# Performance work log

Hardware: AMD Instinct MI355X
Metric: run time of the kernel (lower is better)

Reference implementation:

```python
"""Hybrid decoder trunk: DEPTH layers with parallel head groups (Hymba-style).

Each layer (pre-RMSNorm, plain residual adds):
  x = x + 1/2 * SwiGLU_1(RMSNorm(x))                      # macaron half-step FFN
  h = RMSNorm(x); p = h @ w_in                            # one combined input projection
  p columns -> [MLA | sliding-window GQA + sinks | FoX] head groups
  x = x + concat(o_mla, o_swa, o_fox) @ w_out             # one output projection
  x = x + 1/2 * SwiGLU_2(RMSNorm(x))                      # macaron half-step FFN
Final RMSNorm.

Inputs:  x (BATCH, SEQ, D_MODEL) float32, positions (BATCH, SEQ) int32,
         per-layer parameters stacked along a leading DEPTH axis.
Output:  (BATCH, SEQ, D_MODEL).
"""
import jax, jax.numpy as jnp
from jax import lax
import numpy as np

D_MODEL = 2048
BATCH = 2
SEQ = 8192
DEPTH = 2

RMS_EPS = 1e-6
ROPE_THETA = 10000.0
D_FF = 5632
Q_BLOCK = 128

MLA_HEADS = 8
MLA_Q_LORA = 512
MLA_KV_LORA = 256
MLA_NOPE_DIM = 128
MLA_ROPE_DIM = 64
MLA_V_DIM = 128

SWA_HEADS = 8
SWA_KV_HEADS = 2
SWA_HEAD_DIM = 64
WINDOW = 128

FOX_HEADS = 8
FOX_HEAD_DIM = 64

IN_SPLITS = [
    MLA_Q_LORA,
    MLA_KV_LORA,
    MLA_ROPE_DIM,
    SWA_HEADS * SWA_HEAD_DIM,
    SWA_KV_HEADS * SWA_HEAD_DIM,
    SWA_KV_HEADS * SWA_HEAD_DIM,
    FOX_HEADS * FOX_HEAD_DIM,
    FOX_HEADS * FOX_HEAD_DIM,
    FOX_HEADS * FOX_HEAD_DIM,
    FOX_HEADS,
]
IN_COLS = int(sum(IN_SPLITS))
IN_OFFSETS = [int(o) for o in np.cumsum(IN_SPLITS)[:-1]]
MIX_WIDTH = MLA_HEADS * MLA_V_DIM + SWA_HEADS * SWA_HEAD_DIM + FOX_HEADS * FOX_HEAD_DIM


def rmsnorm(x, g):
    x32 = x.astype(jnp.float32)
    y = x32 * lax.rsqrt(jnp.mean(x32 * x32, axis=-1, keepdims=True) + RMS_EPS)
    return (y * g.astype(jnp.float32)).astype(x.dtype)


def swiglu(h, w_gate, w_up, w_down):
    return (jax.nn.silu(h @ w_gate) * (h @ w_up)) @ w_down


def rope_tables(positions, dim):
    inv_freq = ROPE_THETA ** (-jnp.arange(0, dim, 2, dtype=jnp.float32) / dim)
    ang = positions.astype(jnp.float32)[..., None] * inv_freq
    return jnp.cos(ang), jnp.sin(ang)


def apply_rope(x, cos, sin):
    half = x.shape[-1] // 2
    x1, x2 = x[..., :half], x[..., half:]
    c, s = cos[:, :, None, :], sin[:, :, None, :]
    return jnp.concatenate([x1 * c - x2 * s, x2 * c + x1 * s], axis=-1).astype(x.dtype)


def causal_block_attention(q, k, v, scale, log_f_cum=None):
    """Dense causal softmax attention swept over 128-query blocks.
    q, k: (B, S, H, dq); v: (B, S, H, dv); log_f_cum: optional (B, S, H)
    cumulative log forget gates; adds c[t] - c[s] to logit[t, s] (FoX).
    Returns (B, S, H, dv)."""
    B, S, H, dq = q.shape
    dv = v.shape[-1]
    n = S // Q_BLOCK
    qb = q.reshape(B, n, Q_BLOCK, H, dq).transpose(1, 0, 2, 3, 4)
    key_pos = jnp.arange(S)
    idx = jnp.arange(n)

    def scores_for(i, qi):
        s = jnp.einsum('bqhd,bkhd->bhqk', qi, k).astype(jnp.float32) * scale
        q_pos = i * Q_BLOCK + jnp.arange(Q_BLOCK)
        return s, key_pos[None, :] <= q_pos[:, None]

    def finish(s, mask):
        s = jnp.where(mask[None, None], s, -jnp.inf)
        p = jax.nn.softmax(s, axis=-1).astype(v.dtype)
        return jnp.einsum('bhqk,bkhd->bqhd', p, v)

    if log_f_cum is None:
        def step(args):
            i, qi = args
            s, mask = scores_for(i, qi)
            return finish(s, mask)
        out = lax.map(step, (idx, qb))
    else:
        c_all = log_f_cum.transpose(0, 2, 1)
        cb = log_f_cum.reshape(B, n, Q_BLOCK, H).transpose(1, 0, 3, 2)

        def step(args):
            i, qi, ci = args
            s, mask = scores_for(i, qi)
            s = s + (ci[..., :, None] - c_all[:, :, None, :])
            return finish(s, mask)
        out = lax.map(step, (idx, qb, cb))
    return out.transpose(1, 0, 2, 3, 4).reshape(B, S, H, dv)


def sliding_window_sink_attention(q, k, v, sinks):
    """Causal sliding-window GQA (window WINDOW incl. self) with per-head sink
    logits in the softmax denominator, computed on banded blocks: each block of
    WINDOW queries sees its own block and the previous one.
    q: (B, S, H, d); k, v: (B, S, Hkv, d); sinks: (H,). Returns (B, S, H*d)."""
    B, S, H, d = q.shape
    Hkv = k.shape[2]
    G = H // Hkv
    n = S // WINDOW
    qb = q.reshape(B, n, WINDOW, Hkv, G, d)
    pad = jnp.zeros((B, WINDOW, Hkv, d), k.dtype)
    kp = jnp.concatenate([pad, k], axis=1).reshape(B, n + 1, WINDOW, Hkv, d)
    vp = jnp.concatenate([pad.astype(v.dtype), v], axis=1).reshape(B, n + 1, WINDOW, Hkv, d)
    kw = jnp.concatenate([kp[:, :-1], kp[:, 1:]], axis=2)
    vw = jnp.concatenate([vp[:, :-1], vp[:, 1:]], axis=2)
    s = jnp.einsum('bnqhgd,bnkhd->bnhgqk', qb, kw).astype(jnp.float32) * (d ** -0.5)
    blk = jnp.arange(n)[:, None, None]
    q_pos = blk * WINDOW + jnp.arange(WINDOW)[None, :, None]
    k_pos = (blk - 1) * WINDOW + jnp.arange(2 * WINDOW)[None, None, :]
    mask = (k_pos <= q_pos) & (k_pos > q_pos - WINDOW) & (k_pos >= 0)
    s = jnp.where(mask[None, :, None, None], s, -jnp.inf)
    sink = jnp.broadcast_to(sinks.astype(jnp.float32).reshape(Hkv, G)[None, None, :, :, None, None],
                            s.shape[:-1] + (1,))
    p = jax.nn.softmax(jnp.concatenate([s, sink], axis=-1), axis=-1)[..., :-1]
    o = jnp.einsum('bnhgqk,bnkhd->bnqhgd', p.astype(v.dtype), vw)
    return o.reshape(B, S, H * d)


def hybrid_mixer(h, cos_m, sin_m, cos_s, sin_s, w_in, q_norm, w_q_b, kv_norm, w_kv_b,
                 sinks, forget_bias, w_out):
    B, S, _ = h.shape
    proj = h @ w_in
    (c_q, c_kv, k_rope, q_s, k_s, v_s, q_f, k_f, v_f, f_logit) = jnp.split(proj, IN_OFFSETS, axis=-1)

    q = (rmsnorm(c_q, q_norm) @ w_q_b).reshape(B, S, MLA_HEADS, MLA_NOPE_DIM + MLA_ROPE_DIM)
    q_nope, q_pe = q[..., :MLA_NOPE_DIM], apply_rope(q[..., MLA_NOPE_DIM:], cos_m, sin_m)
    kv = (rmsnorm(c_kv, kv_norm) @ w_kv_b).reshape(B, S, MLA_HEADS, MLA_NOPE_DIM + MLA_V_DIM)
    k_nope, v_m = kv[..., :MLA_NOPE_DIM], kv[..., MLA_NOPE_DIM:]
    k_pe = apply_rope(k_rope[:, :, None, :], cos_m, sin_m)
    q_m = jnp.concatenate([q_nope, q_pe], axis=-1)
    k_m = jnp.concatenate([k_nope, jnp.broadcast_to(k_pe, (B, S, MLA_HEADS, MLA_ROPE_DIM))], axis=-1)
    o_mla = causal_block_attention(q_m, k_m, v_m, (MLA_NOPE_DIM + MLA_ROPE_DIM) ** -0.5)

    q_s = apply_rope(q_s.reshape(B, S, SWA_HEADS, SWA_HEAD_DIM), cos_s, sin_s)
    k_s = apply_rope(k_s.reshape(B, S, SWA_KV_HEADS, SWA_HEAD_DIM), cos_s, sin_s)
    v_s = v_s.reshape(B, S, SWA_KV_HEADS, SWA_HEAD_DIM)
    o_swa = sliding_window_sink_attention(q_s, k_s, v_s, sinks)

    log_f = jax.nn.log_sigmoid(f_logit.astype(jnp.float32) + forget_bias.astype(jnp.float32))
    c = jnp.cumsum(log_f, axis=1)
    o_fox = causal_block_attention(q_f.reshape(B, S, FOX_HEADS, FOX_HEAD_DIM),
                                   k_f.reshape(B, S, FOX_HEADS, FOX_HEAD_DIM),
                                   v_f.reshape(B, S, FOX_HEADS, FOX_HEAD_DIM),
                                   FOX_HEAD_DIM ** -0.5, c)

    mixed = jnp.concatenate([o_mla.reshape(B, S, -1), o_swa, o_fox.reshape(B, S, -1)], axis=-1)
    return mixed @ w_out


def setup_inputs(seed: int = 0) -> dict:
    key = jax.random.key(seed)
    ks = jax.random.split(key, 24)
    f32 = jnp.float32

    def w(k, fan_in, fan_out):
        return jax.random.normal(k, (DEPTH, fan_in, fan_out), f32) * fan_in ** -0.5

    def gain(k, dim):
        return 1.0 + 0.1 * jax.random.normal(k, (DEPTH, dim), f32)

    return {
        "x": jax.random.normal(ks[0], (BATCH, SEQ, D_MODEL), f32),
        "positions": jnp.broadcast_to(jnp.arange(SEQ, dtype=jnp.int32), (BATCH, SEQ)),
        "ffn1_norm": gain(ks[1], D_MODEL),
        "ffn1_w_gate": w(ks[2], D_MODEL, D_FF),
        "ffn1_w_up": w(ks[3], D_MODEL, D_FF),
        "ffn1_w_down": w(ks[4], D_FF, D_MODEL),
        "mix_norm": gain(ks[5], D_MODEL),
        "w_in": w(ks[6], D_MODEL, IN_COLS),
        "mla_q_norm": gain(ks[7], MLA_Q_LORA),
        "mla_w_q_b": w(ks[8], MLA_Q_LORA, MLA_HEADS * (MLA_NOPE_DIM + MLA_ROPE_DIM)),
        "mla_kv_norm": gain(ks[9], MLA_KV_LORA),
        "mla_w_kv_b": w(ks[10], MLA_KV_LORA, MLA_HEADS * (MLA_NOPE_DIM + MLA_V_DIM)),
        "swa_sinks": 0.5 * jax.random.normal(ks[11], (DEPTH, SWA_HEADS), f32),
        "fox_forget_bias": 0.1 * jax.random.normal(ks[12], (DEPTH, FOX_HEADS), f32),
        "w_out": w(ks[13], MIX_WIDTH, D_MODEL),
        "ffn2_norm": gain(ks[14], D_MODEL),
        "ffn2_w_gate": w(ks[15], D_MODEL, D_FF),
        "ffn2_w_up": w(ks[16], D_MODEL, D_FF),
        "ffn2_w_down": w(ks[17], D_FF, D_MODEL),
        "final_norm": 1.0 + 0.1 * jax.random.normal(ks[18], (D_MODEL,), f32),
    }


def reference(x, positions, ffn1_norm, ffn1_w_gate, ffn1_w_up, ffn1_w_down, mix_norm, w_in,
              mla_q_norm, mla_w_q_b, mla_kv_norm, mla_w_kv_b, swa_sinks, fox_forget_bias, w_out,
              ffn2_norm, ffn2_w_gate, ffn2_w_up, ffn2_w_down, final_norm):
    cos_m, sin_m = rope_tables(positions, MLA_ROPE_DIM)
    cos_s, sin_s = rope_tables(positions, SWA_HEAD_DIM)
    for l in range(DEPTH):
        x = x + 0.5 * swiglu(rmsnorm(x, ffn1_norm[l]), ffn1_w_gate[l], ffn1_w_up[l], ffn1_w_down[l])
        x = x + hybrid_mixer(rmsnorm(x, mix_norm[l]), cos_m, sin_m, cos_s, sin_s, w_in[l],
                             mla_q_norm[l], mla_w_q_b[l], mla_kv_norm[l], mla_w_kv_b[l],
                             swa_sinks[l], fox_forget_bias[l], w_out[l])
        x = x + 0.5 * swiglu(rmsnorm(x, ffn2_norm[l]), ffn2_w_gate[l], ffn2_w_up[l], ffn2_w_down[l])
    return rmsnorm(x, final_norm)
```

## Files before the change

kernel.hip:

```cpp
#include <hip/hip_runtime.h>
#include <hip/hip_cooperative_groups.h>
#include <cstdio>
#include <cstdint>
#include <cmath>
namespace cg = cooperative_groups;
namespace pg8 {
#define PG8_LAS __attribute__((address_space(3)))
typedef unsigned short bf16_t;
typedef short bf16x8 __attribute__((ext_vector_type(8)));
typedef float f32x4 __attribute__((ext_vector_type(4)));
typedef unsigned u32x4 __attribute__((ext_vector_type(4)));
constexpr int BM = 256, BK = 64, HALF = 128, HTB = HALF * BK * 2  , STAGE_BYTES = 8 * HTB, NXCD = 8, WGM = 8;

__host__ __device__ __forceinline__ int lds_byte(int r, int c) { const int st = (r >> 4) * 2 + (c >> 5), rr = r & 15, cc = c & 31, ob = rr * 64 + cc * 2; return st * 1024 + (ob ^ (((ob >> 9) & 1) << 5)); }
__host__ __device__ __forceinline__ void stage_rc(int b, int& R, int& C) { const int st = b / 1024, sb = b % 1024, swz = sb ^ (((sb >> 9) & 1) << 5); R = (st >> 1) * 16 + swz / 64; C = (st & 1) * 32 + (swz % 64) / 2; }
__host__ __device__ __forceinline__ int perm32(int rho) { const int n = rho >> 4, i = rho & 15; return 8 * (i >> 2) + 4 * n + (i & 3); }

struct Unit { int pm, pn; };
struct Gemm { const bf16_t* A; const bf16_t* Bt; int M, N, K; int atiled; };

struct StaticOrder {
    int nM, nN, nwg, G, c;
    __host__ __device__ void init(int M, int N, int G_, int c_) { nM = M / BM; nN = N / BM; nwg = nM * nN; G = G_; c = c_; }
    __host__ __device__ bool next(int i, Unit& u) const {
// ... 312 lines not shown
        const float rs = rsqrtf(((sv[0] + sv[1]) + (sv[2] + sv[3])) * (1.0f / 256) + RMS_EPS);
        *(u32x4*)(dst + (size_t)r * 1024 + (2 * hp) * 128 + c8) = pack8(acc[ai][0][m][0], acc[ai][0][m][1], rs);
        *(u32x4*)(dst + (size_t)r * 1024 + (2 * hp + 1) * 128 + c8) = pack8(acc[ai][1][m][0], acc[ai][1][m][1], rs);
        asm volatile("" ::: "memory");
    }
}
enum { EPI_SWIGLU = 0, EPI_RESID = 1, EPI_WIN = 2, EPI_QB = 3, EPI_KVB = 4 };
struct EpiAny {
    static constexpr bool PERM = true, AFTER_DRAIN = false;
    int kind; unsigned char* ws_; const float* base; float* out; float alpha; const float* fbias; LAS float* tbl; int pn_off;
    __device__ __forceinline__ void prefetch(const Unit& u, int idx, int tid) const {
        if (kind == EPI_SWIGLU || kind == EPI_WIN) {
#pragma unroll
            for (int pass = 0; pass < 2; ++pass) {
                const int row = pass * 128 + (tid >> 2), qtr = tid & 3;
                const f32x4* p = (const f32x4*)((const float*)(ws_ + WS_SS) + (size_t)(u.pm * 256 + row) * 32 + qtr * 8);
                const f32x4 sv = p[0] + p[1];
                float s = (sv[0] + sv[1]) + (sv[2] + sv[3]); s += __shfl_xor(s, 1); s += __shfl_xor(s, 2);
                if (qtr == 0) tbl[(idx & 1) * 256 + row] = rsqrtf(s * (1.0f / DM) + RMS_EPS);
                asm volatile("" ::: "memory");
            }
        }
    }
    __device__ __forceinline__ void operator()(const f32x4 (&acc)[2][2][4][2], const Unit& u, int wr, int wc, int fr, int fq, int ui) const {
        const LAS float* t = tbl + (ui & 1) * 256;
#define EPI_WS() unsigned char* ws = ws_; asm volatile("" : "+s"(ws))
        switch (kind) {
        case EPI_SWIGLU: { EPI_WS(); epi_swiglu((bf16_t*)(ws + WS_U + U_HID), t, acc, u, wr, wc, fr, fq); } break;
        case EPI_RESID: { EPI_WS(); epi_resid((bf16_t*)(ws + WS_XB), (float*)(ws + WS_SS), alpha, acc, u, wr, wc, fr, fq); } break;
        case EPI_WIN: { EPI_WS(); epi_win(MixBufs{ws + WS_U}, t, (const f32x2*)(ws + WS_ROPE), fbias, pn_off, acc, u, wr, wc, fr, fq); } break;
        case EPI_QB: { EPI_WS(); epi_qb(MixBufs{ws + WS_U}, (const f32x2*)(ws + WS_ROPE), acc, u, wr, wc, fr, fq); } break;
        default: { EPI_WS(); epi_kvb(MixBufs{ws + WS_U}, acc, u, wr, wc, fr, fq); } break;
        }
    }
};

enum { MAP_ID = 0, MAP_GU = 1, MAP_WIN = 2, MAP_QB = 3, MAP_KVB = 4 };
__device__ __forceinline__ int colmap(int kind, int r, int& which) {
    which = 0;
    const int tile = r >> 8, bj = (r >> 7) & 1, j = r & 127, wc = j >> 5, dd = j & 31;
    switch (kind) {
    case MAP_ID: return r;
    case MAP_GU: which = bj; return tile * 128 + j;
    case MAP_WIN:
        if (tile < 2) return r;
        if (tile == 2) return 512 + (r - 512);
        if (tile < 5) return 832 + ((tile - 3) * 4 + wc) * 64 + bj * 32 + dd;
        if (tile == 5) return wc < 2 ? 1344 + wc * 64 + bj * 32 + dd : 1472 + bj * 64 + (wc - 2) * 32 + dd;
        if (tile == 12) { if (bj == 0) return j < 32 ? 768 + j : (j < 40 ? 3136 + (j - 32) : -1); return j < 32 ? 768 + 32 + j : -1; }
        if (tile < 8) return 1600 + (r - 6 * 256);
        if (tile < 10) return 2112 + (r - 8 * 256);
        return 2624 + (r - 10 * 256);
    case MAP_QB:
        if (tile < 4) return (2 * tile + bj) * 192 + j;
        return ((tile - 4) * 4 + wc) * 192 + 128 + bj * 32 + dd;
    default:
        if (tile < 4) return (2 * tile + bj) * 256 + j;
        return (2 * (tile - 4) + bj) * 256 + 128 + j;
    }
}
struct TrJob { const float* W0; const float* W1; const float* gain; bf16_t* WT; int K, Nsrc, Ndst, kind; };
__device__ __forceinline__ void tr_item(const TrJob& J, LAS float* scr, int item, int lane) {
    const int nblk = J.Ndst / 64, kb = item / nblk, nb = item % nblk, k0 = 64 * kb, n0 = 64 * nb;
    const int n4 = (lane & 15) * 4, krow = lane >> 4;
    int which; const int sc = colmap(J.kind, n0 + n4, which);
    const float* W = J.W0 + (J.W1 ? (long long)which * (J.W1 - J.W0) : 0ll);
    f32x4 v[16];
#pragma unroll
    for (int i = 0; i < 16; ++i) v[i] = sc >= 0 ? *(const f32x4*)(W + (size_t)(k0 + 4 * i + krow) * J.Nsrc + sc) : (f32x4){0.f, 0.f, 0.f, 0.f};
    if (J.gain) {
#pragma unroll
        for (int i = 0; i < 16; ++i) v[i] *= J.gain[k0 + 4 * i + krow];
    }
#pragma unroll
    for (int i = 0; i < 16; ++i) { LAS float* d = scr + (4 * i + krow) * 65 + n4; d[0] = v[i][0]; d[1] = v[i][1]; d[2] = v[i][2]; d[3] = v[i][3]; }
    asm volatile("s_waitcnt lgkmcnt(0)" ::: "memory");
    const int c = lane & 7;
#pragma unroll
    for (int j = 0; j < 8; ++j) { const int n = (lane >> 3) + 8 * j; const LAS float* p = scr + (8 * c) * 65 + n;
        u32x4 o; o[0] = pk2(p[0 * 65], p[1 * 65]); o[1] = pk2(p[2 * 65], p[3 * 65]); o[2] = pk2(p[4 * 65], p[5 * 65]); o[3] = pk2(p[6 * 65], p[7 * 65]);
        *(u32x4*)(J.WT + ((size_t)((n0 + n) >> 8) * (J.K / 64) + kb) * 16384 + ((n0 + n) & 255) * 64 + 8 * c) = o; }
    asm volatile("s_waitcnt lgkmcnt(0)" ::: "memory");
}
__device__ const unsigned long long ROPE_F[32] = {2935890503282001226ull, 2201607287645322120ull, 1650972556229361476ull, 1238054759683200494ull, 928410095122917244ull, 696209354218470131ull, 522083363211519329ull, 391507290861131643ull, 293589050328200123ull, 220160728764532212ull, 165097255622936148ull, 123805475968320049ull, 92841009512291724ull, 69620935421847013ull, 52208336321151933ull, 39150729086113164ull, 29358905032820012ull, 22016072876453221ull, 16509725562293615ull, 12380547596832005ull, 9284100951229172ull, 6962093542184701ull, 5220833632115193ull, 3915072908611316ull, 2935890503282001ull, 2201607287645322ull, 1650972556229361ull, 1238054759683200ull, 928410095122917ull, 696209354218470ull, 522083363211519ull, 391507290861132ull};
constexpr int CTL_BAR_WORD = 1024;
#define XB_TMO      128
#define XB_XCNT(j)  (256  + 64 * (j))
#define XB_XSUB(j)  (1280 + 64 * (j))
#define XB_XGEN(j)  (2304 + 64 * (j))
#define XB_TOP      3328
#define XB_TOPGEN   3392
#define XCD_BAR_WORDS 3456
#define XB_SPIN_CAP (1u << 18)

__device__ __forceinline__ unsigned xb_ld(unsigned* p)              { return __hip_atomic_load(p, __ATOMIC_RELAXED, __HIP_MEMORY_SCOPE_AGENT); }
__device__ __forceinline__ unsigned xb_add(unsigned* p, unsigned v) { return __hip_atomic_fetch_add(p, v, __ATOMIC_RELAXED, __HIP_MEMORY_SCOPE_AGENT); }
__device__ __forceinline__ unsigned xb_xcc_id() { return (unsigned)__builtin_amdgcn_s_getreg((3 << 11) | 20) & 0xFu; }
#define XB_SPIN(cond, bar) do { unsigned _sp = 0; while (cond) { __builtin_amdgcn_s_sleep(1); \
    if ((++_sp & 255u) == 0u) { if (xb_ld(&(bar)[XB_TMO])) break; if (_sp > XB_SPIN_CAP) { atomicAdd(&(bar)[XB_TMO], 1u); break; } } } } while (0)

struct XcdBarrier {
    unsigned* bar; unsigned x;
    volatile LAS unsigned* st;
};

__device__ __forceinline__ XcdBarrier xcd_barrier_post(unsigned* bar, volatile LAS unsigned* st) {
    XcdBarrier b; b.bar = bar; b.x = xb_xcc_id(); b.st = st;
    if (threadIdx.x == 0) (void)xb_add(&bar[XB_XCNT(b.x)], 1u);
    return b;
}
__device__ __forceinline__ void xcd_barrier_complete(unsigned* bar, unsigned x, unsigned& nloc, unsigned& nx) {
    const unsigned G = gridDim.x * gridDim.y * gridDim.z;
    unsigned sum, cnt, mine, sp = 0u;
    for (;;) {
        sum = 0u; cnt = 0u; mine = 0u;
#pragma unroll
        for (unsigned j = 0; j < 16; ++j) { const unsigned c = xb_ld(&bar[XB_XCNT(j)]); sum += c; cnt += (c > 0u) ? 1u : 0u; mine = (j == x) ? c : mine; }
        if (sum == G) break;
        __builtin_amdgcn_s_sleep(1);
        if ((++sp & 255u) == 0u) { if (xb_ld(&bar[XB_TMO])) break; if (sp > XB_SPIN_CAP) { atomicAdd(&bar[XB_TMO], 1u); break; } }
    }
    nloc = mine > 0u ? mine : 1u; nx = cnt > 0u ? cnt : 1u;
}

__device__ __forceinline__ void xcd_barrier(const XcdBarrier& b) {
    asm volatile("s_waitcnt vmcnt(0)" ::: "memory");
    __syncthreads();
    if (threadIdx.x == 0) {
        unsigned* bar = b.bar;
        __builtin_amdgcn_s_waitcnt(0);
        unsigned nloc = b.st[0], nx = b.st[1];
        if (nloc == 0u) { xcd_barrier_complete(bar, b.x, nloc, nx); b.st[0] = nloc; b.st[1] = nx; }
        const unsigned old = xb_add(&bar[XB_XSUB(b.x)], 1u);
        const unsigned gen = old / nloc;
        if (old + 1u == (gen + 1u) * nloc) {
            __builtin_amdgcn_fence(__ATOMIC_RELEASE, "agent");
            asm volatile("s_waitcnt vmcnt(0)" ::: "memory");
            const unsigned og = xb_add(&bar[XB_TOP], 1u);
            const unsigned tg = og / nx;
            if (og + 1u == (tg + 1u) * nx) xb_add(&bar[XB_TOPGEN], 1u);
            else XB_SPIN(xb_ld(&bar[XB_TOPGEN]) == tg, bar);
            __builtin_amdgcn_fence(__ATOMIC_ACQUIRE, "agent");
            xb_add(&bar[XB_XGEN(b.x)], 1u);
            asm volatile("s_waitcnt vmcnt(0)" ::: "memory");
        } else {
            XB_SPIN(xb_ld(&bar[XB_XGEN(b.x)]) == gen, bar);
            __builtin_amdgcn_fence(__ATOMIC_ACQUIRE, "agent");
            asm volatile("s_waitcnt vmcnt(0)" ::: "memory");
        }
    }
    __syncthreads();
}

constexpr int CTL_WORDS = CTL_BAR_WORD + XCD_BAR_WORDS;
struct Args { const float* in[20]; float* out; unsigned char* ws; int ph_lo, ph_hi; };

typedef const Args __attribute__((address_space(4)))* KArgsP;
#ifndef DEFER_L1
#define DEFER_L1 1
#endif
__device__ __forceinline__ TrJob make_job(KArgsP a, unsigned char* ws, int l, int j) {
    unsigned char* wl = ws + WS_W + (size_t)l * LAYER_W;
    const int i0 = j == 0 ? 3 : j == 1 ? 5 : j == 2 ? 7 : j == 3 ? 9 : j == 4 ? 11 : j == 5 ? 14 : j == 6 ? 16 : 18;
    const int ig = j == 0 ? 2 : j == 2 ? 6 : j == 3 ? 8 : j == 4 ? 10 : j == 6 ? 15 : -1;
    const int K = (j == 1 || j == 7) ? DFF : j == 3 ? 512 : j == 4 ? 256 : DM;
    const int Nsrc = (j == 0 || j == 6) ? DFF : j == 2 ? NIN_SRC : j == 3 ? 1536 : DM;
    const int Ndst = (j == 0 || j == 6) ? NGU : j == 2 ? NIN : j == 3 ? 1536 : DM;
    const int kind = (j == 0 || j == 6) ? MAP_GU : j == 2 ? MAP_WIN : j == 3 ? MAP_QB : j == 4 ? MAP_KVB : MAP_ID;
    const size_t lwo = j == 0 ? LW_GU1 : j == 1 ? LW_D1 : j == 2 ? LW_IN : j == 3 ? LW_QB : j == 4 ? LW_KV : j == 5 ? LW_OUT : j == 6 ? LW_GU2 : LW_D2;
    TrJob J;
    J.W0 = a->in[i0] + (size_t)l * K * Nsrc; J.W1 = (j == 0 || j == 6) ? a->in[i0 + 1] + (size_t)l * K * Nsrc : nullptr;
    J.gain = ig >= 0 ? a->in[ig >= 0 ? ig : 0] + l * K : nullptr; J.WT = (bf16_t*)(wl + lwo); J.K = K; J.Nsrc = Nsrc; J.Ndst = Ndst; J.kind = kind;
    return J;
}
constexpr int TRN[8] = {(NGU / 64) * (DM / 64), (DM / 64) * (DFF / 64), (NIN / 64) * (DM / 64), (1536 / 64) * (512 / 64), (2048 / 64) * (256 / 64), (DM / 64) * (DM / 64), (NGU / 64) * (DM / 64), (DM / 64) * (DFF / 64)};
constexpr int NTR = TRN[0] + TRN[1] + TRN[2] + TRN[3] + TRN[4] + TRN[5] + TRN[6] + TRN[7];
constexpr int CV_PER_WAVE = 9, CV_PER_ITEM = 8 * CV_PER_WAVE, NCV = (NTR + CV_PER_ITEM - 1) / CV_PER_ITEM;
__device__ __forceinline__ void conv_item(KArgsP a, unsigned char* ws, int c, LAS unsigned char* lds) {
    int tid_l = threadIdx.x; asm volatile("" : "+v"(tid_l)); const int tid = tid_l, lane = tid & 63, wave = __builtin_amdgcn_readfirstlane(tid >> 6);
    LAS float* scr = (LAS float*)(lds + wave * 16640);
#pragma nounroll
    for (int k = 0; k < CV_PER_WAVE; ++k) {
        int t = c * CV_PER_ITEM + wave * CV_PER_WAVE + k;
        if (t >= NTR) break;
        int j = 0;
#pragma unroll
        for (int q = 0; q < 7; ++q) if (j == q && t >= TRN[q]) { t -= TRN[q]; j = q + 1; }
        const TrJob J = make_job(a, ws, 1, j);
        tr_item(J, scr, t, lane);
    }
}
__device__ __forceinline__ void prep_phase(KArgsP a, LAS unsigned char* lds) {
    int tid_l = threadIdx.x; asm volatile("" : "+v"(tid_l)); const int tid = tid_l, lane = tid & 63, wave = tid >> 6;
    const int gw = blockIdx.x * 8 + wave, NGW = gridDim.x * 8;
    unsigned char* ws = a->ws;
    if (blockIdx.x == 0) for (int i = tid; i < CTL_WORDS; i += 512) ((unsigned*)(ws + WS_CTL))[i] = 0u;
    LAS float* scr = (LAS float*)(lds + wave * 16640);
#pragma nounroll
    for (int l = 0; l < (DEFER_L1 ? 1 : DEPTH); ++l) {
#pragma nounroll
        for (int j = 0; j < 8; ++j) {
            const TrJob J = make_job(a, ws, l, j);
            const int nitems = (J.Ndst / 64) * (J.K / 64);
            for (int it = gw; it < nitems; it += NGW) tr_item(J, scr, it, lane);
        }
    }
    const float* x = a->in[0]; bf16_t* XB = (bf16_t*)(ws + WS_XB); float* SS = (float*)(ws + WS_SS);
    for (int m = gw; m < M; m += NGW) {
        const f32x4* xr = (const f32x4*)(x + (size_t)m * DM) + lane; float s = 0.f;
        unsigned long long* o8 = (unsigned long long*)(XB + (size_t)m * DM) + lane;
#pragma unroll
        for (int j = 0; j < 8; ++j) { const f32x4 v = xr[64 * j]; s += (v[0] * v[0] + v[1] * v[1]) + (v[2] * v[2] + v[3] * v[3]);
            o8[64 * j] = (unsigned long long)pk2(v[0], v[1]) | ((unsigned long long)pk2(v[2], v[3]) << 32); }
        s = wave_sum(s);
        if (lane < 32) SS[(size_t)m * 32 + lane] = lane == 0 ? s : 0.f;
    }
    const int* pos = (const int*)a->in[1]; f32x2* ROPE = (f32x2*)(ws + WS_ROPE);
    for (int e = blockIdx.x * 512 + tid; e < M * 32; e += gridDim.x * 512) {
        const int m = e >> 5, i = e & 31;
        const unsigned long long u = (unsigned long long)(long long)pos[m] * ROPE_F[i];
        const float y = (float)(int)(u >> 32) * (0.25f * 6.283185307179586f / 4294967296.0f), y2 = y * y;
        float sn = y * (1.0f + y2 * (-1.0f / 6 + y2 * (1.0f / 120 + y2 * (-1.0f / 5040 + y2 * (1.0f / 362880)))));
        float cs = 1.0f + y2 * (-0.5f + y2 * (1.0f / 24 + y2 * (-1.0f / 720 + y2 * (1.0f / 40320 + y2 * (-1.0f / 3628800)))));
        const float s2 = 2.0f * sn * cs, c2 = 1.0f - 2.0f * sn * sn; sn = 2.0f * s2 * c2; cs = 1.0f - 2.0f * s2 * s2;
        ROPE[e] = (f32x2){(float)cs, (float)sn};
    }
}

__device__ __forceinline__ void scan_phase(const MixBufs& B, LAS unsigned char* lds) {
    int tid_l = threadIdx.x; asm volatile("" : "+v"(tid_l)); const int tid = tid_l, lane = tid & 63, wave = tid >> 6;
    LAS float* wt = (LAS float*)(lds + LDS_X);
    for (int item = blockIdx.x; item < 256; item += gridDim.x) {
        const int seq = item >> 4, chunk = item & 15, b = seq >> 3, h = seq & 7;
        const size_t tok = (size_t)b * SEQ + chunk * 512 + tid;
        float v = mLOGF(B)[tok * 8 + h];
#pragma unroll
        for (int o = 1; o < 64; o <<= 1) { const float t = __shfl_up(v, o); if (lane >= o) v += t; }
        if (lane == 63) wt[wave] = v;
        __syncthreads();
        float pre = 0.f;
        for (int w = 0; w < wave; ++w) pre += wt[w];
        v += pre;
        mCUM(B)[tok * 8 + h] = v;
        if (tid == 511) mCHS(B)[seq * 16 + chunk] = v;
        float k2 = 0.f;
        { const u32x4* kr = (const u32x4*)(mKF(B) + tok * 512 + h * 64);
#pragma unroll
          for (int j = 0; j < 8; ++j) { const u32x4 w = kr[j];
#pragma unroll
              for (int e = 0; e < 4; ++e) { const float lo = __uint_as_float(w[e] << 16), hi2 = __uint_as_float(w[e] & 0xffff0000u); k2 += lo * lo + hi2 * hi2; } } }
#pragma unroll
        for (int o = 1; o < 64; o <<= 1) k2 = fmaxf(k2, __shfl_xor(k2, o));
        __syncthreads();
        if (lane == 0) wt[wave] = k2;
        __syncthreads();
        if (tid == 0) { float mxk = wt[0]; for (int w = 1; w < 8; ++w) mxk = fmaxf(mxk, wt[w]); mKNM(B)[seq * 16 + chunk] = mxk; }
        __syncthreads();
    }
}

#define MFMA32(a, b, c) __builtin_amdgcn_mfma_f32_32x32x16_bf16((a), (b), (c), 0, 0, 0)
__device__ __forceinline__ bf16x8 packp(const f32x16& p, int s) {
    u32x4 w; w[0] = pk2(p[8 * s], p[8 * s + 1]); w[1] = pk2(p[8 * s + 2], p[8 * s + 3]); w[2] = pk2(p[8 * s + 4], p[8 * s + 5]); w[3] = pk2(p[8 * s + 6], p[8 * s + 7]);
    return __builtin_bit_cast(bf16x8, w);
}
template <int DQ, int DK1, int DV, int MODE>
__device__ __forceinline__ void attn_item(const bf16_t* Qp, int ldq, const bf16_t* K1, int ldk1, const bf16_t* K2, const bf16_t* Vp, int ldv, bf16_t* Op,
                                          const float* CUM, const float* CHS, int h, float sink2, int b, int qb, LAS unsigned char* lds) {
    constexpr int KS = DQ * 2 + 16, VS = DV * 2 + 64, KBYTES = 64 * KS, VBYTES = 64 * VS;
    constexpr int OFF_K = 0, OFF_V = 2 * KBYTES, OFF_CK = OFF_V + 2 * VBYTES, OFF_PRE = OFF_CK + 512;
    static_assert(KS % 16 == 0 && VS % 16 == 0 && OFF_PRE + 256 <= LDS_X, "attention staging geometry");
    int tid_l = threadIdx.x; asm volatile("" : "+v"(tid_l));
    const int tid = tid_l, lane = tid & 63, wave = __builtin_amdgcn_readfirstlane(tid >> 6), r32 = lane & 31, hi = lane >> 5;
    const size_t tok0 = (size_t)b * SEQ;
    const int q0 = qb * 256, q0w = q0 + wave * 32, qpos = q0w + r32;
    LAS float* PRE = (LAS float*)(lds + OFF_PRE);
    int kt0 = 0; const int kt1 = 4 * (qb + 1);
    if (MODE == 2) { kt0 = 4 * qb - 2; if (kt0 < 0) kt0 = 0; }
    float cq2 = 0.f, crefloc = 0.f;
    if (MODE == 1) {
        const int cq = qb >> 1;
        if (tid == 0) { float acc = 0.f; PRE[cq] = 0.f; for (int c = cq - 1; c >= 0; --c) { acc -= CHS[(b * 8 + h) * 16 + c]; PRE[c] = acc; } }
        crefloc = CUM[(tok0 + q0) * 8 + h];
        cq2 = (CUM[(tok0 + qpos) * 8 + h] - crefloc) * LOG2E;
        __syncthreads();
    }
    bf16x8 qf[DQ / 16];
    { const bf16_t* qrow = Qp + (tok0 + qpos) * (size_t)ldq + hi * 8;
#pragma unroll
      for (int ks = 0; ks < DQ / 16; ++ks) qf[ks] = *(const bf16x8*)(qrow + ks * 16); }
    if (MODE == 1) {
        LAS float* WQ = (LAS float*)(lds + OFF_PRE + 64); LAS int* KT0 = (LAS int*)(lds + OFF_PRE + 128);
        float q2 = 0.f;
#pragma unroll
        for (int ks = 0; ks < DQ / 16; ++ks)
#pragma unroll
            for (int e = 0; e < 8; ++e) { const float x = __uint_as_float((unsigned)(unsigned short)qf[ks][e] << 16); q2 += x * x; }
        { auto rr = __builtin_amdgcn_permlane32_swap(__float_as_uint(q2), __float_as_uint(q2), false, false); q2 = __uint_as_float(rr[0]) + __uint_as_float(rr[1]); }
#pragma unroll
        for (int o = 1; o < 32; o <<= 1) q2 = fmaxf(q2, __shfl_xor(q2, o));
        if (lane == 0) WQ[wave] = q2;
        if (tid == 0) KT0[0] = 0;
        __syncthreads();
        float qm = WQ[0], km = CHS[256 + (b * 8 + h) * 16];
#pragma unroll
        for (int w = 1; w < 8; ++w) qm = fmaxf(qm, WQ[w]);
        for (int c = 1; c < 16; ++c) km = fmaxf(km, CHS[256 + (b * 8 + h) * 16 + c]);
        const float T = (150.0f + 1.0f + 2.02f * sqrtf(qm) * sqrtf(km)) * (1.0f / LOG2E);
        if (tid < 128) {
            bool skip = false;
            if (tid < 4 * qb) { const size_t sl = tok0 + (size_t)tid * 64 + 63; skip = ((CUM[sl * 8 + h] - crefloc) + PRE[tid >> 3]) >= T; }
            const unsigned long long bal = __builtin_amdgcn_ballot_w64(skip);
            const int lead = bal == ~0ull ? 64 : __builtin_ctzll(~bal);
            if (lane == 0) { if (wave == 0) { if (lead < 64) KT0[0] = lead; else KT0[0] = 64; } }
            __builtin_amdgcn_s_waitcnt(0);
            if (wave == 1 && lane == 0) WQ[8] = (float)lead;
        }
        __syncthreads();
        { int k0s = KT0[0]; if (k0s == 64) k0s = 64 + (int)WQ[8]; kt0 = k0s; }
        __syncthreads();
    }
    float ckreg = 0.f;
    constexpr int KCH = KS / 16, KDAT = DQ / 8, VCH = VS / 16, VDAT = DV / 8;
    auto dma_k = [&](int kt, int buf) {
        const bf16_t* k1t = K1 + (tok0 + (size_t)kt * 64) * (size_t)ldk1; const bf16_t* k2t = K2 + (tok0 + (size_t)kt * 64) * (size_t)(DQ - DK1);
#pragma unroll
        for (int j = 0; j < (KCH + 7) / 8; ++j) { const int i = j * 8 + wave;
            if (i < KCH) { const int c = i * 64 + lane, row = c / KCH; int ch = c - row * KCH; if (ch >= KDAT) ch = KDAT - 1;
                const bf16_t* src = (DK1 == DQ || ch * 8 < DK1) ? k1t + (unsigned)(row * ldk1 + ch * 8) : k2t + (unsigned)(row * (DQ - DK1) + (ch * 8 - DK1));
                __builtin_amdgcn_global_load_lds((const unsigned*)src, (LAS unsigned*)(lds + OFF_K + buf * KBYTES + i * 1024), 16, 0, 0); } }
    };
    auto dma_v = [&](int kt, int buf) {
        const bf16_t* vt = Vp + (tok0 + (size_t)kt * 64) * (size_t)ldv;
#pragma unroll
        for (int j = 0; j < (VCH + 7) / 8; ++j) { const int i = j * 8 + wave;
            if (i < VCH) { const int c = i * 64 + lane, row = c / VCH; int ch = c - row * VCH; if (ch >= VDAT) ch = VDAT - 1;
                __builtin_amdgcn_global_load_lds((const unsigned*)(vt + (unsigned)(row * ldv + ch * 8)), (LAS unsigned*)(lds + OFF_V + buf * VBYTES + i * 1024), 16, 0, 0); } }
        if (MODE == 1 && tid < 64) ckreg = ((CUM[(tok0 + (size_t)kt * 64 + tid) * 8 + h] - crefloc) + PRE[kt >> 3]) * LOG2E;
    };
    auto store_ck = [&](int buf) { if (MODE == 1 && tid < 64) *(LAS float*)(lds + OFF_CK + buf * 256 + tid * 4) = ckreg; };
    auto qk = [&](int buf, f32x16& a0, f32x16& a1) {
#pragma unroll
        for (int i = 0; i < 16; ++i) { a0[i] = 0.f; a1[i] = 0.f; }
        const LAS unsigned char* kb = lds + OFF_K + buf * KBYTES + r32 * KS + hi * 16;
#pragma unroll
        for (int ks = 0; ks < DQ / 16; ++ks) {
            const bf16x8 k0 = *(const LAS bf16x8*)(kb + ks * 32), k1 = *(const LAS bf16x8*)(kb + 32 * KS + ks * 32);
            a0 = MFMA32(k0, qf[ks], a0); a1 = MFMA32(k1, qf[ks], a1);
        }
    };
    f32x16 o[DV / 32];
#pragma unroll
    for (int d = 0; d < DV / 32; ++d)
#pragma unroll
        for (int i = 0; i < 16; ++i) o[d][i] = 0.f;
    float m_run = -1e30f, l_run = 0.f;
    dma_k(kt0, 0); dma_v(kt0, 0); store_ck(0);
    if (kt0 + 1 < kt1) dma_k(kt0 + 1, 1);
    asm volatile("s_waitcnt vmcnt(0)" ::: "memory");
    __syncthreads();
    f32x16 p0, p1, n0, n1;
    qk(0, p0, p1);
    for (int kt = kt0; kt < kt1; ++kt) {
        const int cur = (kt - kt0) & 1; const bool more1 = kt + 1 < kt1, more2 = kt + 2 < kt1;
        if (more2) dma_k(kt + 2, cur);
        if (more1) dma_v(kt + 1, cur ^ 1);
        {
            if (MODE == 1) {
                const LAS float* ck = (const LAS float*)(lds + OFF_CK + cur * 256);
#pragma unroll
                for (int g = 0; g < 4; ++g) { const f32x4 c0 = *(const LAS f32x4*)(ck + 8 * g + 4 * hi), c1 = *(const LAS f32x4*)(ck + 32 + 8 * g + 4 * hi);
#pragma unroll
                    for (int i = 0; i < 4; ++i) { p0[4 * g + i] += cq2 - c0[i]; p1[4 * g + i] += cq2 - c1[i]; } }
            }
            const bool diag = (64 * kt + 63 > q0w) || (MODE == 2 && 64 * kt <= q0w + 31 - 128);
            if (diag) {
#pragma unroll
                for (int i = 0; i < 16; ++i) { const int key = 64 * kt + (i & 3) + 8 * (i >> 2) + 4 * hi;
                    bool ok0 = key <= qpos, ok1 = key + 32 <= qpos;
                    if (MODE == 2) { ok0 = ok0 && key > qpos - 128; ok1 = ok1 && key + 32 > qpos - 128; }
                    if (!ok0) p0[i] = -INFINITY; if (!ok1) p1[i] = -INFINITY; }
            }
        }
        float mn;
        {
            float ma = fmaxf(fmaxf(p0[0], p0[1]), p1[0]), mb = fmaxf(fmaxf(p0[2], p0[3]), p1[1]);
            ma = fmaxf(fmaxf(ma, p1[2]), p1[3]);
#pragma unroll
            for (int i = 4; i < 16; i += 4) { ma = fmaxf(fmaxf(ma, p0[i]), p0[i + 1]); mb = fmaxf(fmaxf(mb, p0[i + 2]), p0[i + 3]); ma = fmaxf(fmaxf(ma, p1[i]), p1[i + 1]); mb = fmaxf(fmaxf(mb, p1[i + 2]), p1[i + 3]); }
            float mx = fmaxf(ma, mb);
            { auto rr = __builtin_amdgcn_permlane32_swap(__float_as_uint(mx), __float_as_uint(mx), false, false); mx = fmaxf(__uint_as_float(rr[0]), __uint_as_float(rr[1])); }
            mn = fmaxf(m_run, mx);
            const float alpha = __builtin_amdgcn_exp2f(m_run - mn);
            const bool grew = mn > m_run; m_run = mn;
            l_run *= alpha;
            if (__builtin_amdgcn_ballot_w64(grew) != 0ull) {
#pragma unroll
                for (int d = 0; d < DV / 32; ++d) o[d] *= alpha;
            }
        }
        bf16x8 pf[4];
        {
            qk(cur ^ 1, n0, n1);
            float rs0 = 0.f, rs1 = 0.f;
#pragma unroll
            for (int i = 0; i < 16; ++i) { p0[i] = __builtin_amdgcn_exp2f(p0[i] - mn); p1[i] = __builtin_amdgcn_exp2f(p1[i] - mn); rs0 += p0[i]; rs1 += p1[i]; }
            l_run += rs0 + rs1;
            pf[0] = packp(p0, 0); pf[1] = packp(p0, 1); pf[2] = packp(p1, 0); pf[3] = packp(p1, 1);
            __builtin_amdgcn_sched_group_barrier(0x100, 4, 0);
#pragma unroll
            for (int i = 0; i < DQ / 8; ++i) {
                __builtin_amdgcn_sched_group_barrier(0x100, 1, 0);
                __builtin_amdgcn_sched_group_barrier(0x008, 1, 0);
                __builtin_amdgcn_sched_group_barrier(0x002, DQ == 192 ? 4 : 12, 0);
                __builtin_amdgcn_sched_group_barrier(0x400, DQ == 192 ? 3 : 8, 0);
            }
            asm volatile("" : "+v"(pf[0]), "+v"(pf[1]), "+v"(pf[2]), "+v"(pf[3]), "+v"(l_run));
        }
        {
            const LAS unsigned char* vb = lds + OFF_V + cur * VBYTES + (4 * hi + ((lane & 15) >> 2)) * VS + (16 * ((lane >> 4) & 1) + 4 * (lane & 3)) * 2;
#pragma unroll
            for (int d = 0; d < DV / 32; ++d)
#pragma unroll
                for (int kk = 0; kk < 4; ++kk) {
                    const v4i16_t lo = __builtin_amdgcn_ds_read_tr16_b64_v4i16((LAS v4i16_t*)(vb + (16 * kk) * VS + d * 64));
                    const v4i16_t hh = __builtin_amdgcn_ds_read_tr16_b64_v4i16((LAS v4i16_t*)(vb + (16 * kk + 8) * VS + d * 64));
                    const bf16x8 vf = {lo[0], lo[1], lo[2], lo[3], hh[0], hh[1], hh[2], hh[3]};
                    o[d] = MFMA32(vf, pf[kk], o[d]);
                    if (kk == 3) asm volatile("" ::: "memory");
                }
        }
        if (more1) store_ck(cur ^ 1);
        asm volatile("s_waitcnt vmcnt(0)" ::: "memory");
        __syncthreads();
        p0 = n0; p1 = n1;
    }
    float l; { auto rr = __builtin_amdgcn_permlane32_swap(__float_as_uint(l_run), __float_as_uint(l_run), false, false); l = __uint_as_float(rr[0]) + __uint_as_float(rr[1]); }
    if (MODE == 2) l += __builtin_amdgcn_exp2f(sink2 - m_run);
    const float inv = 1.0f / l;
    bf16_t* orow = Op + (tok0 + qpos) * (size_t)DM;
#pragma unroll
    for (int d = 0; d < DV / 32; ++d)
#pragma unroll
        for (int g = 0; g < 4; ++g) { u32x2 w; w[0] = pk2(o[d][4 * g] * inv, o[d][4 * g + 1] * inv); w[1] = pk2(o[d][4 * g + 2] * inv, o[d][4 * g + 3] * inv);
            *(u32x2*)(orow + 32 * d + 8 * g + 4 * hi) = w; }
}

__device__ __forceinline__ void final_phase(float* out, const bf16_t* XB, const float* SS, const float* g) {
    int tid_l = threadIdx.x; asm volatile("" : "+v"(tid_l)); const int tid = tid_l, lane = tid & 63, wave = tid >> 6;
    const int gw = blockIdx.x * 8 + wave, NGW = gridDim.x * 8;
    for (int m = gw; m < M; m += NGW) {
        const float rs = rsqrtf(sum_ss(SS + (size_t)m * 32, 8) * (1.0f / DM) + RMS_EPS);
        const u32x4* xr = (const u32x4*)(XB + (size_t)m * DM) + lane; f32x4* orow = (f32x4*)(out + (size_t)m * DM); const f32x4* gr = (const f32x4*)g;
#pragma unroll
        for (int j = 0; j < 4; ++j) { const u32x4 w = xr[64 * j]; const int c4 = (64 * j + lane) * 2;
            orow[c4] = bf_lo4(w) * rs * gr[c4]; orow[c4 + 1] = bf_hi4(w) * rs * gr[c4 + 1]; }
    }
}

#ifndef PH_MASK
#define PH_MASK 255
#endif
constexpr int N_STEPS = 22;
__device__ __forceinline__ void attn_phase(KArgsP ka, unsigned char* ws, const float* sinks, int l, int cidx, LAS unsigned char* lds) {
    LAS int* slot = (LAS int*)(lds + LDS_X + 1024);
    unsigned* counter = (unsigned*)(ws + WS_CTL) + cidx;
    const MixBufs B{ws + WS_U};
    int tid_l = threadIdx.x; asm volatile("" : "+v"(tid_l)); const int tid = tid_l;
    for (;;) {
        __syncthreads();
        if (tid == 0) *slot = (int)atomicAdd(counter, 1u);
        __syncthreads();
        int idx = *slot;
        if (DEFER_L1 && l == 0) {
            if (idx >= 6 * NCV + (1536 - 5 * NCV)) break;
            if (idx < 6 * NCV) { const int g = idx / 6, pos = idx - 6 * g; if (pos == 5) { conv_item(ka, ws, g, lds); continue; } idx = 5 * g + pos; }
            else idx = 5 * NCV + (idx - 6 * NCV);
        }
        if (idx >= 1536) break;
        const int kind = idx >> 9, r = idx & 511, qb = 31 - (r >> 4), bh = r & 15, b = bh >> 3, h = bh & 7;
#if PH_MASK & 64
        if (kind == 0)
            attn_item<192, 128, 128, 0>(mQM(B) + h * 192, 1536, mKM(B) + h * 128, 1024, mKPE(B), mVM(B) + h * 128, 1024, mMIX(B) + h * 128, nullptr, nullptr, h, 0.f, b, qb, lds);
        else
#endif
        if (kind == 1)
            attn_item<64, 64, 64, 1>(mQF(B) + h * 64, 512, mKF(B) + h * 64, 512, nullptr, mVF(B) + h * 64, 512, mMIX(B) + 1536 + h * 64, mCUM(B), mCHS(B), h, 0.f, b, qb, lds);
        else
            attn_item<64, 64, 64, 2>(mQS(B) + h * 64, 512, mKS(B) + (h >> 2) * 64, 128, nullptr, mVS(B) + (h >> 2) * 64, 128, mMIX(B) + 1024 + h * 64, nullptr, nullptr, h, sinks[h] * LOG2E, b, qb, lds);
    }
}
__device__ __forceinline__ bool probe_rep(int st) {
#if defined(PROBE_MASK) && PROBE_MASK
    if (st == 0) return (PROBE_MASK >> 10) & 1;
    if (st >= N_STEPS - 1) return false;
    const int l = (st - 1) / 10, s = (st - 1) - 10 * l;
    if (s == 1 && l != 0) return false;
    return (PROBE_MASK >> s) & 1;
#else
    return false;
#endif
}
__global__ void __launch_bounds__(512, 2) mega_fwd(Args a) {
    extern __shared__ __attribute__((aligned(16))) unsigned char lds_raw[];
    LAS unsigned char* lds = (LAS unsigned char*)lds_raw;
    cg::grid_group grid = cg::this_grid();
    typedef const Args __attribute__((address_space(4)))* KArgs;
    const int ph_lo = a.ph_lo, ph_hi = a.ph_hi;
    int rep = 0; bool xb_posted = false;
    if (threadIdx.x < 2) ((LAS unsigned*)(lds + LDS_X + 2048))[threadIdx.x] = 0u;
    __syncthreads();
#pragma nounroll
    for (int st = ph_lo; st < ph_hi; (PROBE_MASK != 0 && rep == 0 && probe_rep(st)) ? (rep = 1) : (rep = 0, ++st)) {
        const int l = (st - 1) / 10, s = (st - 1) - 10 * l;
        const bool is_layer = st > 0 && st < N_STEPS - 1;
        KArgs ka = (KArgs)__builtin_amdgcn_kernarg_segment_ptr(); asm volatile("" : "+s"(ka));
        unsigned char* ws = ka->ws;
        if (st > ph_lo && !(is_layer && s == 4)) {
            XcdBarrier xb_; xb_.bar = (unsigned*)(ws + WS_CTL) + CTL_BAR_WORD; xb_.x = xb_xcc_id(); xb_.st = (volatile LAS unsigned*)(lds + LDS_X + 2048);
            if (!xb_posted) { grid.sync(); (void)xcd_barrier_post(xb_.bar, xb_.st); xb_posted = true; }
            else xcd_barrier(xb_);
        }
#if PH_MASK & 1
        if (st == 0) { prep_phase(ka, lds); continue; }
#endif
#if PH_MASK & 2
        if (st == N_STEPS - 1) { final_phase(ka->out, (const bf16_t*)(ws + WS_XB), (const float*)(ws + WS_SS), ka->in[19]); continue; }
#endif
        if (!is_layer) continue;
#if PH_MASK & 4
        if (s == 5) { scan_phase(MixBufs{ws + WS_U}, lds); continue; }
#endif
#if PH_MASK & 8
        if (s == 6) { attn_phase(ka, ws, ka->in[12] + l * 8, l, l + 2 * rep, lds); continue; }
#endif
#if PH_MASK & 16
        if (s == 5 || s == 6) continue;
        const int cb = blockIdx.x; int sub_g = gridDim.x, sub_c = cb;
        const bool split_ok = gridDim.x >= 128;
        unsigned char* wl = ws + WS_W + (size_t)l * LAYER_W;
        pg8::Gemm g; EpiAny E; E.tbl = (LAS float*)(lds + LDS_X); E.ws_ = ws; E.base = nullptr; E.out = ka->out; E.alpha = 0.f; E.fbias = nullptr; E.pn_off = 0;
        const bf16_t* XB = (const bf16_t*)(ws + WS_XB); const bf16_t* HID = (const bf16_t*)(ws + WS_U + U_HID);
        switch (s) {
        case 0: g = pg8::Gemm{XB, (const bf16_t*)(wl + LW_GU1), M, NGU, DM, 0}; E.kind = EPI_SWIGLU; break;
        case 8: g = pg8::Gemm{XB, (const bf16_t*)(wl + LW_GU2), M, NGU, DM, 0}; E.kind = EPI_SWIGLU; break;
        case 1: g = pg8::Gemm{HID, (const bf16_t*)(wl + LW_D1), M, DM, DFF, 1}; E.kind = EPI_RESID; E.base = l == 0 ? ka->in[0] : (const float*)ka->out; E.alpha = 0.5f; break;
        case 9: g = pg8::Gemm{HID, (const bf16_t*)(wl + LW_D2), M, DM, DFF, 1}; E.kind = EPI_RESID; E.base = ka->out; E.alpha = 0.5f; break;
        case 7: g = pg8::Gemm{(const bf16_t*)(ws + WS_U + U_MIX), (const bf16_t*)(wl + LW_OUT), M, DM, DM, 0}; E.kind = EPI_RESID; E.base = ka->out; E.alpha = 1.0f; break;
        case 2: g = pg8::Gemm{XB, (const bf16_t*)(wl + LW_IN), M, split_ok ? NIN - 256 : NIN, DM, 0}; E.kind = EPI_WIN; E.fbias = ka->in[13] + l * 8; break;
        case 3:
            if (split_ok && cb < 64) { g = pg8::Gemm{XB, (const bf16_t*)(wl + LW_IN) + (size_t)(NIN - 256) * DM, M, 256, DM, 0}; E.kind = EPI_WIN; E.fbias = ka->in[13] + l * 8; E.pn_off = 12; sub_g = 64; }
            else { g = pg8::Gemm{(const bf16_t*)(ws + WS_U + U_CQ), (const bf16_t*)(wl + LW_QB), M, 1536, 512, 0}; E.kind = EPI_QB; if (split_ok) { sub_g = gridDim.x - 64; sub_c = cb - 64; } }
            break;
        default:
            if (split_ok && cb < 64) continue;
            g = pg8::Gemm{(const bf16_t*)(ws + WS_U + U_CKV), (const bf16_t*)(wl + LW_KV), M, 2048, 256, 0}; E.kind = EPI_KVB; if (split_ok) { sub_g = gridDim.x - 64; sub_c = cb - 64; }
            break;
        }
        pg8::StaticOrder S; S.init(g.M, g.N, sub_g, sub_c);
        pg8::gemm_phase<EpiAny, pg8::StaticOrder, true, true>(lds, g, S, E);
#endif
    }
#if defined(PROBE_SYNCS)
    for (int i = 0; i < PROBE_SYNCS; ++i) grid.sync();
#endif
}

#ifndef MK_PER_PHASE
#define MK_PER_PHASE 0
#endif
extern "C" void kernel_launch(void* const* d_in, const int* in_sizes, int n_in, void* d_out, int out_size, void* d_ws, size_t ws_size, hipStream_t stream) {
    static int grid = 0;
    if (grid == 0) {
        if (n_in != 20 || out_size != M * DM || ws_size < WS_END) { fprintf(stderr, "kernel_launch: unexpected shapes (n_in %d out %d ws %zu need %zu)\n", n_in, out_size, ws_size, (size_t)WS_END); grid = -1; return; }
        int dev = 0, cus = 0, per_cu = 0;
        hipGetDevice(&dev); hipDeviceGetAttribute(&cus, hipDeviceAttributeMultiprocessorCount, dev);
        if (hipFuncSetAttribute((const void*)mega_fwd, hipFuncAttributeMaxDynamicSharedMemorySize, LDS_BYTES) != hipSuccess) { fprintf(stderr, "kernel_launch: hipFuncSetAttribute failed\n"); grid = -1; return; }
        hipOccupancyMaxActiveBlocksPerMultiprocessor(&per_cu, (const void*)mega_fwd, 512, LDS_BYTES);
        if (per_cu < 1) per_cu = 1;
        grid = cus * per_cu;
    }
    if (grid < 0) return;
    Args a{};
    for (int i = 0; i < 20; ++i) a.in[i] = (const float*)d_in[i];
    a.out = (float*)d_out; a.ws = (unsigned char*)d_ws;
#if MK_PER_PHASE
    for (int ph = 0; ph < N_STEPS; ++ph) { a.ph_lo = ph; a.ph_hi = ph + 1; hipLaunchKernelGGL(mega_fwd, dim3(grid), dim3(512), LDS_BYTES, stream, a); }
#else
    a.ph_lo = 0; a.ph_hi = N_STEPS;
    void* args[] = {&a};
    hipError_t e = hipLaunchCooperativeKernel((const void*)mega_fwd, dim3(grid), dim3(512), args, LDS_BYTES, stream);
    if (e != hipSuccess) fprintf(stderr, "cooperative launch failed: %s (grid %d)\n", hipGetErrorString(e), grid);
#endif
}
```

Before: 5.937 ms.

## Use per-XCD local barriers at FFN phase seams with XCD-aware block renumbering

Result: no change. 5.902 ms (-0.6%).

```diff
diff --git a/kernel.hip b/kernel.hip
--- a/kernel.hip
+++ b/kernel.hip
@@ -488,7 +488,24 @@
     __syncthreads();
 }
 
-constexpr int CTL_WORDS = CTL_BAR_WORD + XCD_BAR_WORDS;
+constexpr int CTL_LOC_SUB = 4608, CTL_LOC_GEN = 5632;
+constexpr int CTL_WORDS = 6720;
+static_assert(CTL_BAR_WORD + XCD_BAR_WORDS <= CTL_LOC_SUB && CTL_LOC_GEN + 64 * 16 <= CTL_WORDS && CTL_WORDS * 4 <= (int)WS_W, "control words");
+__device__ __forceinline__ void xcc_local_barrier(unsigned* ctl, unsigned x, volatile LAS unsigned* st) {
+    asm volatile("s_waitcnt vmcnt(0)" ::: "memory");
+    __syncthreads();
+    if (threadIdx.x == 0) {
+        __builtin_amdgcn_s_waitcnt(0);
+        const unsigned nloc = st[0];
+        unsigned* sub = ctl + CTL_LOC_SUB + 64 * x; unsigned* gen = ctl + CTL_LOC_GEN + 64 * x;
+        const unsigned old = xb_add(sub, 1u), g = old / nloc;
+        if (old + 1u == (g + 1u) * nloc) xb_add(gen, 1u);
+        else XB_SPIN(xb_ld(gen) == g, ctl + CTL_BAR_WORD);
+        __builtin_amdgcn_fence(__ATOMIC_ACQUIRE, "agent");
+        asm volatile("s_waitcnt vmcnt(0)" ::: "memory");
+    }
+    __syncthreads();
+}
 struct Args { const float* in[20]; float* out; unsigned char* ws; int ph_lo, ph_hi; };
 
 typedef const Args __attribute__((address_space(4)))* KArgsP;
@@ -743,7 +760,6 @@
             for (int i = 0; i < 16; ++i) { p0[i] = __builtin_amdgcn_exp2f(p0[i] - mn); p1[i] = __builtin_amdgcn_exp2f(p1[i] - mn); rs0 += p0[i]; rs1 += p1[i]; }
             l_run += rs0 + rs1;
             pf[0] = packp(p0, 0); pf[1] = packp(p0, 1); pf[2] = packp(p1, 0); pf[3] = packp(p1, 1);
-            __builtin_amdgcn_sched_group_barrier(0x100, 4, 0);
 #pragma unroll
             for (int i = 0; i < DQ / 8; ++i) {
                 __builtin_amdgcn_sched_group_barrier(0x100, 1, 0);
@@ -854,8 +870,21 @@
         unsigned char* ws = ka->ws;
         if (st > ph_lo && !(is_layer && s == 4)) {
             XcdBarrier xb_; xb_.bar = (unsigned*)(ws + WS_CTL) + CTL_BAR_WORD; xb_.x = xb_xcc_id(); xb_.st = (volatile LAS unsigned*)(lds + LDS_X + 2048);
-            if (!xb_posted) { grid.sync(); (void)xcd_barrier_post(xb_.bar, xb_.st); xb_posted = true; }
-            else xcd_barrier(xb_);
+            LAS unsigned* vc = (LAS unsigned*)(lds + LDS_X + 2064);
+            if (!xb_posted) {
+                grid.sync(); (void)xcd_barrier_post(xb_.bar, xb_.st); xb_posted = true;
+                unsigned* ctl = (unsigned*)(ws + WS_CTL);
+                if (threadIdx.x == 0) vc[1] = atomicAdd(ctl + 64 + xb_.x, 1u);
+                xcd_barrier(xb_);
+                if (threadIdx.x == 0) { bool ok = (gridDim.x % 8) == 0 && xb_.x < 8; for (int j = 0; j < 8; ++j) ok = ok && (__hip_atomic_load(ctl + 64 + j, __ATOMIC_RELAXED, __HIP_MEMORY_SCOPE_AGENT) == gridDim.x / 8);
+                    vc[0] = ok ? vc[1] * 8u + xb_.x : blockIdx.x; vc[2] = ok ? 1u : 0u; }
+                __syncthreads();
+            }
+            else {
+                const bool local_seam = is_layer && (s == 1 || s == 8 || s == 9 || (s == 0 && l > 0)) && vc[2] != 0u;
+                if (local_seam) xcc_local_barrier((unsigned*)(ws + WS_CTL), xb_.x, xb_.st);
+                else xcd_barrier(xb_);
+            }
         }
 #if PH_MASK & 1
         if (st == 0) { prep_phase(ka, lds); continue; }
@@ -872,7 +901,7 @@
 #endif
 #if PH_MASK & 16
         if (s == 5 || s == 6) continue;
-        const int cb = blockIdx.x; int sub_g = gridDim.x, sub_c = cb;
+        const int cb = (int)((LAS unsigned*)(lds + LDS_X + 2064))[0]; int sub_g = gridDim.x, sub_c = cb;
         const bool split_ok = gridDim.x >= 128;
         unsigned char* wl = ws + WS_W + (size_t)l * LAYER_W;
         pg8::Gemm g; EpiAny E; E.tbl = (LAS float*)(lds + LDS_X); E.ws_ = ws; E.base = nullptr; E.out = ka->out; E.alpha = 0.f; E.fbias = nullptr; E.pn_off = 0;
```
